# Kernel optimization log

Hardware: AMD Instinct MI355X
Metric: run time of the kernel (lower is better)

Reference implementation:

```python
import math
import jax, jax.numpy as jnp
from jax import lax

D_MODEL = 1024
BATCH = 16
SEQ = 2048
DEPTH = 2

GRID_W = 64
N_BRANCH = 4
BRANCH_W = 512
EPS = 1e-6

DN_HEADS = 4
DN_DK = 128
DN_DV = 128
DN_CONV = 5
DN_CHUNK = 64
NA_HEADS = 8
NA_DH = 64
NA_ROWS = 8
NA_COLS = 16
GA_HEADS = 4
GA_KV_HEADS = 2
GA_DH = 128
GA_BLOCK = 128
ROPE_THETA = 10000.0
ML_HEADS = 4
ML_DK = 64
ML_DV = 128
ML_CHUNK = 64

PROJ_SIZES = (
    DN_HEADS * (2 * DN_DK + DN_DV),
    2 * DN_HEADS,
    2 * DN_HEADS,
    BRANCH_W,
    3 * NA_HEADS * NA_DH,
    BRANCH_W,
    GA_HEADS * GA_DH,
    GA_KV_HEADS * GA_DH,
    GA_KV_HEADS * GA_DH,
    BRANCH_W,
    ML_HEADS * ML_DK,
    ML_HEADS * ML_DK,
    ML_HEADS * ML_DV,
    2 * ML_HEADS,
    2 * ML_HEADS,
    ML_HEADS * ML_DV,
    BRANCH_W,
    N_BRANCH * D_MODEL,
)


F32 = jnp.float32


def _rms(x, g):
    xf = x.astype(F32)
    y = xf * lax.rsqrt(jnp.mean(xf * xf, axis=-1, keepdims=True) + EPS)
    return (y * g.astype(F32)).astype(x.dtype)


def _l2n(x):
    return x * lax.rsqrt(jnp.sum(x * x, axis=-1, keepdims=True) + EPS)


def _heads(x, h):
    B, S, _ = x.shape
    return x.reshape(B, S, h, -1).transpose(0, 2, 1, 3)


def _merge_heads(x):
    B, H, S, d = x.shape
    return x.transpose(0, 2, 1, 3).reshape(B, S, H * d)


def _split(p, sizes):
    out, o = [], 0
    for s in sizes:
        out.append(p[..., o:o + s])
        o += s
    return out


def _centred_conv(x, w):
    K = w.shape[0]
    S = x.shape[1]
    pad = K // 2
    xp = jnp.pad(x, ((0, 0), (pad, pad), (0, 0)))
    out = xp[:, 0:S] * w[0]
    for j in range(1, K):
        out = out + xp[:, j:j + S] * w[j]
    return out


def _gated_delta(q, k, v, g, beta):
    B, H, S, dk = q.shape
    dv = v.shape[-1]
    C = DN_CHUNK
    N = S // C
    q = q.reshape(B, H, N, C, dk)
    k = k.reshape(B, H, N, C, dk)
    v = v.reshape(B, H, N, C, dv)
    g = g.reshape(B, H, N, C)
    beta = beta.reshape(B, H, N, C)
    gc = jnp.cumsum(g, axis=-1)
    causal = jnp.tril(jnp.ones((C, C), bool))
    strict = jnp.tril(jnp.ones((C, C), bool), -1)
    diff = gc[..., :, None] - gc[..., None, :]
    decay = jnp.where(causal, jnp.exp(jnp.where(causal, diff, 0.0)), 0.0)
    kk = jnp.einsum('bhnid,bhnjd->bhnij', k, k)
    a_mat = jnp.eye(C, dtype=q.dtype) + jnp.where(strict, beta[..., :, None] * kk * decay, 0.0)
    rhs = jnp.concatenate([v * beta[..., None], k * (beta * jnp.exp(gc))[..., None]], axis=-1)
    sol = lax.linalg.triangular_solve(a_mat, rhs, left_side=True, lower=True, unit_diagonal=True)
    u, w = sol[..., :dv], sol[..., dv:]
    qk = jnp.einsum('bhnid,bhnjd->bhnij', q, k) * decay
    q_dec = q * jnp.exp(gc)[..., None]
    k_dec = k * jnp.exp(gc[..., -1:] - gc)[..., None]
    g_tot = jnp.exp(gc[..., -1])
    xs = tuple(jnp.moveaxis(t, 2, 0) for t in (qk, q_dec, k_dec, u, w, g_tot))

    def step(state, inp):
        qk_n, qd_n, kd_n, u_n, w_n, gt_n = inp
        v_new = u_n - jnp.einsum('bhcd,bhde->bhce', w_n, state)
        o = jnp.einsum('bhcd,bhde->bhce', qd_n, state) + jnp.einsum('bhij,bhje->bhie', qk_n, v_new)
        state = state * gt_n[..., None, None] + jnp.einsum('bhcd,bhce->bhde', kd_n, v_new)
        return state, o

    s0 = jnp.zeros((B, H, dk, dv), q.dtype)
    _, o = lax.scan(step, s0, xs)
    return jnp.moveaxis(o, 0, 2).reshape(B, H, S, dv)


def _mixer_deltanet(qkv, a_pre, b_pre, z, conv_w, a_log, dt_bias, norm_g):
    B, S, _ = qkv.shape
    qkv = jax.nn.silu(_centred_conv(qkv, conv_w))
    q, k, v = _split(qkv, (DN_HEADS * DN_DK, DN_HEADS * DN_DK, DN_HEADS * DN_DV))
    q = _l2n(_heads(q, DN_HEADS).astype(F32)) * (DN_DK ** -0.5)
    k = _l2n(_heads(k, DN_HEADS).astype(F32))
    v = _heads(v, DN_HEADS).astype(F32)
    a_pre = a_pre.reshape(B, S, 2, DN_HEADS).transpose(2, 0, 3, 1).astype(F32)
    b_pre = b_pre.reshape(B, S, 2, DN_HEADS).transpose(2, 0, 3, 1).astype(F32)
    g = -jnp.exp(a_log.astype(F32))[:, None, :, None] * jax.nn.softplus(a_pre + dt_bias.astype(F32)[:, None, :, None])
    beta = jax.nn.sigmoid(b_pre)
    o_f = _gated_delta(q, k, v, g[0], beta[0])
    fl = lambda t: jnp.flip(t, axis=2)
    o_b = fl(_gated_delta(fl(q), fl(k), fl(v), fl(g[1]), fl(beta[1])))
    o = _rms(o_f + o_b, norm_g)
    return _merge_heads(o).astype(z.dtype) * jax.nn.silu(z)


def _neighbourhood_attention(q, k, v, rpb):
    B, H, S, dh = q.shape
    rows = S // GRID_W
    kr = min(NA_ROWS, rows)
    qg = q.reshape(B, H, rows, GRID_W, dh)
    kg = k.reshape(B, H, rows, GRID_W, dh)
    vg = v.reshape(B, H, rows, GRID_W, dh)
    r = jnp.arange(rows)
    r0 = jnp.clip(r - kr // 2, 0, rows - kr)
    key_rows = r0[:, None] + jnp.arange(kr)[None, :]
    kw = kg[:, :, key_rows]
    vw = vg[:, :, key_rows]
    s = jnp.einsum('bhrqd,bhrkwd->bhrqkw', qg, kw).astype(F32) * (dh ** -0.5)
    c = jnp.arange(GRID_W)
    c0 = jnp.clip(c - NA_COLS // 2, 0, GRID_W - NA_COLS)
    in_win = (c[None, :] >= c0[:, None]) & (c[None, :] < c0[:, None] + NA_COLS)
    row_off = key_rows - r[:, None] + NA_ROWS - 1
    col_off = jnp.clip(c[None, :] - c[:, None], -(NA_COLS - 1), NA_COLS - 1) + NA_COLS - 1
    bias = rpb[:, row_off[:, None, :, None], col_off[None, :, None, :]]
    s = jnp.where(in_win[:, None, :], s + bias[None].astype(F32), -jnp.inf)
    p = jax.nn.softmax(s.reshape(B, H, rows, GRID_W, kr * GRID_W), axis=-1)
    p = p.reshape(B, H, rows, GRID_W, kr, GRID_W).astype(v.dtype)
    o = jnp.einsum('bhrqkw,bhrkwd->bhrqd', p, vw)
    return o.reshape(B, H, S, dh)


def _mixer_natten(qkv, z, q_g, k_g, rpb):
    q, k, v = _split(qkv, (NA_HEADS * NA_DH,) * 3)
    q = _rms(_heads(q, NA_HEADS), q_g)
    k = _rms(_heads(k, NA_HEADS), k_g)
    v = _heads(v, NA_HEADS)
    o = _neighbourhood_attention(q, k, v, rpb)
    return _merge_heads(o) * jax.nn.silu(z)


def _rope_tables(S, dtype):
    t = jnp.arange(S)
    row = (t // GRID_W).astype(F32)
    col = (t % GRID_W).astype(F32)
    m = GA_DH // 4
    inv = ROPE_THETA ** (-jnp.arange(m, dtype=F32) / m)
    ar = row[:, None] * inv
    ac = col[:, None] * inv
    return (jnp.cos(ar).astype(dtype), jnp.sin(ar).astype(dtype),
            jnp.cos(ac).astype(dtype), jnp.sin(ac).astype(dtype))


def _rope_axis(x, cos, sin):
    m = x.shape[-1] // 2
    x1, x2 = x[..., :m], x[..., m:]
    return jnp.concatenate([x1 * cos - x2 * sin, x1 * sin + x2 * cos], axis=-1)


def _axial_rope(x, cr, sr, cc, sc):
    half = x.shape[-1] // 2
    return jnp.concatenate([_rope_axis(x[..., :half], cr, sr), _rope_axis(x[..., half:], cc, sc)], axis=-1)


def _gqa_blocked(q, k, v):
    B, Hk, G, S, dh = q.shape
    nb = S // GA_BLOCK
    qb = q.reshape(B, Hk, G, nb, GA_BLOCK, dh).transpose(3, 0, 1, 2, 4, 5)

    def one(qi):
        s = jnp.einsum('bkgqd,bksd->bkgqs', qi, k).astype(F32) * (dh ** -0.5)
        p = jax.nn.softmax(s, axis=-1).astype(v.dtype)
        return jnp.einsum('bkgqs,bksd->bkgqd', p, v)

    o = lax.map(one, qb)
    return o.transpose(1, 2, 3, 0, 4, 5).reshape(B, Hk * G, S, dh)


def _mixer_gqa(q, k, v, z, q_g, k_g, rope):
    B, S, _ = q.shape
    q = _axial_rope(_rms(_heads(q, GA_HEADS), q_g), *rope)
    k = _axial_rope(_rms(_heads(k, GA_KV_HEADS), k_g), *rope)
    v = _heads(v, GA_KV_HEADS)
    q = q.reshape(B, GA_KV_HEADS, GA_HEADS // GA_KV_HEADS, S, GA_DH)
    o = _gqa_blocked(q, k, v)
    return _merge_heads(o) * jax.nn.silu(z)


def _mlstm_chunked(q, k, v, ig, lf):
    B, H, S, dk = q.shape
    dv = v.shape[-1]
    C = ML_CHUNK
    N = S // C
    q = q.reshape(B, H, N, C, dk)
    k = k.reshape(B, H, N, C, dk)
    v = v.reshape(B, H, N, C, dv)
    ig = ig.reshape(B, H, N, C)
    bcum = jnp.cumsum(lf.reshape(B, H, N, C), axis=-1)
    xs = tuple(jnp.moveaxis(t, 2, 0) for t in (q, k, v, ig, bcum))
    causal = jnp.tril(jnp.ones((C, C), bool))

    def step(carry, inp):
        c_st, n_st, m_st = carry
        q_n, k_n, v_n, ig_n, b_n = inp
        d_log = jnp.where(causal, b_n[..., :, None] - b_n[..., None, :] + ig_n[..., None, :], -jnp.inf)
        m_inter = b_n + m_st[..., None]
        m = jnp.maximum(jnp.max(d_log, axis=-1), m_inter)
        s = jnp.einsum('bhid,bhjd->bhij', q_n, k_n) * jnp.exp(d_log - m[..., None])
        inter = jnp.exp(m_inter - m)
        numer = inter[..., None] * jnp.einsum('bhid,bhde->bhie', q_n, c_st) + jnp.einsum('bhij,bhje->bhie', s, v_n)
        denom = inter * jnp.einsum('bhid,bhd->bhi', q_n, n_st) + jnp.sum(s, axis=-1)
        h = numer / jnp.maximum(jnp.abs(denom), jnp.exp(-m))[..., None]
        b_last = b_n[..., -1]
        w_log = b_last[..., None] - b_n + ig_n
        m_new = jnp.maximum(b_last + m_st, jnp.max(w_log, axis=-1))
        dec = jnp.exp(b_last + m_st - m_new)
        wk = k_n * jnp.exp(w_log - m_new[..., None])[..., None]
        c_st = dec[..., None, None] * c_st + jnp.einsum('bhcd,bhce->bhde', wk, v_n)
        n_st = dec[..., None] * n_st + jnp.sum(wk, axis=-2)
        return (c_st, n_st, m_new), h

    init = (jnp.zeros((B, H, dk, dv), q.dtype), jnp.zeros((B, H, dk), q.dtype), jnp.zeros((B, H), q.dtype))
    _, h = lax.scan(step, init, xs)
    return jnp.moveaxis(h, 0, 2).reshape(B, H, S, dv)


def _mixer_mlstm(q, k, v, i_pre, f_pre, o_pre, z, i_bias, f_bias, norm_g):
    B, S, _ = q.shape
    q = _heads(q, ML_HEADS).astype(F32)
    k = _heads(k, ML_HEADS).astype(F32) * (ML_DK ** -0.5)
    v = _heads(v, ML_HEADS).astype(F32)
    ig = i_pre.reshape(B, S, 2, ML_HEADS).transpose(2, 0, 3, 1).astype(F32) + i_bias.astype(F32)[:, None, :, None]
    lf = jax.nn.log_sigmoid(f_pre.reshape(B, S, 2, ML_HEADS).transpose(2, 0, 3, 1).astype(F32)
                            + f_bias.astype(F32)[:, None, :, None])
# ... rest of the reference not shown
```

## Files before the change

### kernel.hip

```cpp
#include <hip/hip_runtime.h>
#include <hip/hip_cooperative_groups.h>
namespace cg = cooperative_groups;

typedef unsigned short u16;
using bf16x8 = __attribute__((ext_vector_type(8))) short;
using f32x4 = __attribute__((ext_vector_type(4))) float;
using u32x4 = __attribute__((ext_vector_type(4))) unsigned;
using u32x2 = __attribute__((ext_vector_type(2))) unsigned;

constexpr int D = 1024, SEQ = 2048, BATCH = 16, DEPTH = 2, PROJW = 11808;
constexpr int NPASS = 2, BP = BATCH / NPASS, TH = BP * SEQ;
constexpr int NW1 = 7808;
constexpr int NWIN = NW1 + 4096;
constexpr float EPS = 1e-6f;
constexpr int NCHK = BP * 4 * 32;
constexpr size_t LDS_BYTES = 73728;

struct Params {
  const float* x; const float* norm_g; const float* w_in; const float* conv_a; const float* dn_a_log;
  const float* dn_dt_bias; const float* dn_norm_g; const float* na_q_norm; const float* na_k_norm;
  const float* na_rpb; const float* ga_q_norm; const float* ga_k_norm; const float* ml_i_bias;
  const float* ml_f_bias; const float* ml_norm_g; const float* w_branch; const float* w_out;
  float* out;
  u16* WinT; u16* WbT; u16* WoT;
// ... 592 lines not shown
    float r[4];
#pragma unroll
    for (int j = 0; j < 4; j++) r[j] = cur.beta[j] * (cur.v[n][j] - cur.egc[j] * kS[n][j]);
    u32x2 o;
    o.x = pack2(r[0], r[1]);
    o.y = pack2(r[2], r[3]);
    *(u32x2*)(sRT + (n * 16 + fr) * 72 + 16 * w + fq * 4) = o;
  }
  lds_barrier();
  f32x4 vn[2];
  vn[0] = vn[1] = f32x4{0, 0, 0, 0};
#pragma unroll
  for (int ks = 0; ks < 2; ks++)
#pragma unroll
    for (int n = 0; n < 2; n++) vn[n] = MFMA(cur.ta[ks], ldfrag(sRT + (n * 16 + fr) * 72 + ks * 32 + fq * 8), vn[n]);
  f32x4 qS[2];
  qS[0] = qS[1] = f32x4{0, 0, 0, 0};
#pragma unroll
  for (int ks = 0; ks < 4; ks++) {
#pragma unroll
    for (int n = 0; n < 2; n++) qS[n] = MFMA(lt.qa[ks], ldfrag(sST + (n * 16 + fr) * 136 + ks * 32 + fq * 8), qS[n]);
  }
  dn_load_q(lt, p, bl, h, d, cnn, w, fr, fq);
#pragma unroll
  for (int n = 0; n < 2; n++) {
    u32x2 o;
    o.x = pack2(vn[n][0], vn[n][1]);
    o.y = pack2(vn[n][2], vn[n][3]);
    *(u32x2*)(sVnT + (n * 16 + fr) * 72 + 16 * w + fq * 4) = o;
  }
  lds_barrier();
  f32x4 oo[2];
  oo[0] = oo[1] = f32x4{0, 0, 0, 0};
#pragma unroll
  for (int m = 0; m < 2; m++)
#pragma unroll
    for (int n = 0; n < 2; n++) Sacc[m][n] *= cur.gtot;
#pragma unroll
  for (int ks = 0; ks < 2; ks++) {
    bf16x8 vbf[2];
#pragma unroll
    for (int n = 0; n < 2; n++) vbf[n] = ldfrag(sVnT + (n * 16 + fr) * 72 + ks * 32 + fq * 8);
#pragma unroll
    for (int n = 0; n < 2; n++) oo[n] = MFMA(lt.pa[ks], vbf[n], oo[n]);
#pragma unroll
    for (int m = 0; m < 2; m++)
#pragma unroll
      for (int n = 0; n < 2; n++) Sacc[m][n] = MFMA(lt.kd[m][ks], vbf[n], Sacc[m][n]);
  }
#pragma unroll
  for (int n = 0; n < 2; n++)
#pragma unroll
    for (int j = 0; j < 4; j++) {
      int ip = 16 * w + fq * 4 + j;
      size_t t = tbase + cb + (d ? 63 - ip : ip);
      og[t * 512 + h * 128 + sl * 32 + n * 16 + fr] = f2bf(cur.egc[j] * qS[n][j] + oo[n][j]);
    }
  dn_load_pk(lt, p, bl, h, d, cnn, w, fr, fq);
}
__device__ __forceinline__ void dn_scan_item(const Params& p, int item, char* smem) {
  const int tid = otid(), lane = tid & 63, w = tid >> 6, fr = lane & 15, fq = lane >> 4;
  const int sl = item & 3, d = (item >> 2) & 1, h = (item >> 3) & 3, bl = item >> 5;
  u16* sST = (u16*)smem;
  u16* sRT = sST + 32 * 136;
  u16* sVnT = sRT + 32 * 72;
  const size_t tbase = (size_t)bl * SEQ;
  u16* og = p.Aqkv + (size_t)d * TH * 512;
  f32x4 Sacc[2][2];
#pragma unroll
  for (int m = 0; m < 2; m++)
#pragma unroll
    for (int n = 0; n < 2; n++) Sacc[m][n] = f32x4{0, 0, 0, 0};
  DnStep sa, sb;
  DnLate lt;
  dn_load(sa, p, bl, h, d, sl, 0, w, fr, fq);
  dn_load_q(lt, p, bl, h, d, 0, w, fr, fq);
  dn_load_pk(lt, p, bl, h, d, 0, w, fr, fq);
  __syncthreads();
  for (int cn = 0; cn < 32; cn += 2) {
    dn_load(sb, p, bl, h, d, sl, cn + 1, w, fr, fq);
    dn_step(p, bl, sa, lt, Sacc, sST, sRT, sVnT, og, tbase, cn, d, h, sl, w, fr, fq);
    if (cn + 2 < 32) dn_load(sa, p, bl, h, d, sl, cn + 2, w, fr, fq);
    dn_step(p, bl, sb, lt, Sacc, sST, sRT, sVnT, og, tbase, cn + 1, d, h, sl, w, fr, fq);
  }
  __syncthreads();
}

struct MlStep { u32x4 q[2], k[2], v; };
__device__ __forceinline__ void ml_load(MlStep& s, const Params& p, size_t tbase, int h, int d, int sl, int cn,
                                        int tid) {
  const int c = d ? 31 - cn : cn, cb = c * 64;
#pragma unroll
  for (int i = 0; i < 2; i++) {
    int cidx = tid + i * 256, ip = cidx >> 3, kc = cidx & 7;
    const size_t t = tbase + cb + (d ? 63 - ip : ip);
    s.q[i] = *(const u32x4*)(p.Dqkv + t * 1024 + h * 64 + kc * 8);
    s.k[i] = *(const u32x4*)(p.Dqkv + t * 1024 + 256 + h * 64 + kc * 8);
  }
  {
    int ip = tid >> 2, kc = tid & 3;
    const size_t t = tbase + cb + (d ? 63 - ip : ip);
    s.v = *(const u32x4*)(p.Dqkv + t * 1024 + 512 + h * 128 + sl * 32 + kc * 8);
  }
}
struct MlG { float ipre, fpre; };
__device__ __forceinline__ void ml_gload(MlG& g, const Params& p, size_t tbase, int h, int d, int cn, int lane) {
  const int c = d ? 31 - cn : cn, cb = c * 64, ip = lane;
  const size_t t = tbase + cb + (d ? 63 - ip : ip);
  g.ipre = p.Sm[t * 32 + 16 + d * 4 + h];
  g.fpre = p.Sm[t * 32 + 24 + d * 4 + h];
}
__device__ __forceinline__ void ml_gates(const MlG& g, int lane, float ib, float fb, float* sG) {
  const int ip = lane;
  float ig = g.ipre + ib;
  float lf = logsigmoidf_(g.fpre + fb);
  float b = lf;
#pragma unroll
  for (int off = 1; off < 64; off <<= 1) {
    float v = __shfl_up(b, off);
    if (lane >= off) b += v;
  }
  float a = ig - b;
  float pm = a;
#pragma unroll
  for (int off = 1; off < 64; off <<= 1) {
    float v = __shfl_up(pm, off);
    if (lane >= off) pm = fmaxf(pm, v);
  }
  const float pml = __shfl(pm, 63);
  sG[ip] = a;
  sG[64 + ip] = pm;
  sG[128 + ip] = b;
  sG[192 + ip] = __expf(a - pml);
  sG[256 + ip] = 0.125f * __expf(fminf(pml - pm, 80.f));
}
struct MlCtx {
  u16 *sQ, *sK, *sKT, *sS, *sVT, *sCT;
  float* sGall;
  u16* og;
  size_t tbase;
  float ib, fb;
  int h, d, sl, tid, lane, w, fr, fq, vf;
};
__device__ __forceinline__ void ml_step(const Params& p, const MlStep& cur, const MlG& gnext, f32x4 (&Cacc)[3],
                                        float& m_st, const MlCtx& x, int cn) {
  u16 *sQ = x.sQ, *sK = x.sK, *sKT = x.sKT, *sS = x.sS, *sVT = x.sVT, *sCT = x.sCT;
  float* sGall = x.sGall;
  u16* og = x.og;
  const size_t tbase = x.tbase;
  const float ib = x.ib, fb = x.fb;
  const int h = x.h, d = x.d, sl = x.sl, tid = x.tid, lane = x.lane, w = x.w, fr = x.fr, fq = x.fq;
    const int c = d ? 31 - cn : cn;
  const int cb = c * 64;
  const float* sA = sGall + (cn & 1) * 320;
  const float* sEa = sA + 192;
  const float* sEp = sA + 256;
  const float* sPm = sA + 64;
  const float* sBv = sA + 128;
  const float pm_last = sPm[63], b_last = sBv[63];
#pragma unroll
  for (int i = 0; i < 2; i++) {
    int cidx = tid + i * 256, ip = cidx >> 3, kc = cidx & 7;
    *(u32x4*)(sQ + ip * 72 + kc * 8) = cur.q[i];
    *(u32x4*)(sK + ip * 72 + kc * 8) = cur.k[i];
    u32x4 uk = cur.k[i];
    float wsc = sEa[ip] * 0.125f;
    u16* dst = sKT + (kc * 8) * 72 + ((((ip >> 3) ^ kc) & 7) * 8) + (ip & 7);
#pragma unroll
    for (int e = 0; e < 4; e++) {
      unsigned pk = pack2(bf2f((u16)(uk[e] & 0xffff)) * wsc, __uint_as_float(uk[e] & 0xffff0000u) * wsc);
      dst[(2 * e) * 72] = (u16)(pk & 0xffff);
      dst[(2 * e + 1) * 72] = (u16)(pk >> 16);
    }
  }
  {
    int ip = tid >> 2, kc = tid & 3;
    u32x4 uv = cur.v;
    u16* dst = sVT + (kc * 8) * 72 + ((((ip >> 3) ^ kc) & 7) * 8) + (ip & 7);
#pragma unroll
    for (int e = 0; e < 4; e++) {
      dst[(2 * e) * 72] = (u16)(uv[e] & 0xffff);
      dst[(2 * e + 1) * 72] = (u16)(uv[e] >> 16);
    }
  }
#pragma unroll
  for (int n = 0; n < 3; n++) {
    u32x2 o;
    o.x = pack2(Cacc[n][0], Cacc[n][1]);
    o.y = pack2(Cacc[n][2], Cacc[n][3]);
    *(u32x2*)(sCT + (n * 16 + fr) * 72 + 16 * w + fq * 4) = o;
  }
  lds_barrier();
  if (w == 3 && cn + 1 < 32) ml_gates(gnext, lane, ib, fb, sGall + ((cn + 1) & 1) * 320);
  {
    f32x4 s1[4];
#pragma unroll
    for (int n = 0; n < 4; n++) s1[n] = f32x4{0, 0, 0, 0};
#pragma unroll
    for (int ks = 0; ks < 2; ks++) {
      bf16x8 qa = ldfrag(sQ + (16 * w + fr) * 72 + ks * 32 + fq * 8);
#pragma unroll
      for (int n = 0; n < 4; n++) s1[n] = MFMA(qa, ldfrag(sK + (n * 16 + fr) * 72 + ks * 32 + fq * 8), s1[n]);
    }
    float eaj[4], epi[4];
#pragma unroll
    for (int n = 0; n < 4; n++) eaj[n] = sEa[n * 16 + fr];
#pragma unroll
    for (int j = 0; j < 4; j++) epi[j] = sEp[16 * w + fq * 4 + j];
#pragma unroll
    for (int n = 0; n < 4; n++)
#pragma unroll
      for (int j = 0; j < 4; j++) {
        int i = 16 * w + fq * 4 + j, jj = n * 16 + fr;
        float v = s1[n][j] * eaj[n] * epi[j];
        sS[i * 72 + jj] = f2bf(jj <= i ? v : 0.f);
      }
  }
  lds_barrier();
  f32x4 qC[3], SV[3], dC[3];
#pragma unroll
  for (int n = 0; n < 3; n++) qC[n] = SV[n] = dC[n] = f32x4{0, 0, 0, 0};
#pragma unroll
  for (int ks = 0; ks < 2; ks++) {
    bf16x8 qa = ldfrag(sQ + (16 * w + fr) * 72 + ks * 32 + fq * 8);
    bf16x8 sa = ldfrag(sS + (16 * w + fr) * 72 + ks * 32 + fq * 8);
    bf16x8 ka = ldfrag(sKT + (16 * w + fr) * 72 + ((((ks * 4 + fq) ^ (2 * w + (fr >> 3))) & 7) * 8));
#pragma unroll
    for (int n = 0; n < 3; n++) {
      bf16x8 cbf = ldfrag(sCT + (n * 16 + fr) * 72 + ks * 32 + fq * 8);
      bf16x8 vbf = ldfrag(sVT + (n * 16 + fr) * 72 + ((((ks * 4 + fq) ^ (2 * n + (fr >> 3))) & 7) * 8));
      qC[n] = MFMA(qa, cbf, qC[n]);
      SV[n] = MFMA(sa, vbf, SV[n]);
      dC[n] = MFMA(ka, vbf, dC[n]);
    }
  }
#pragma unroll
  for (int j = 0; j < 4; j++) {
    int i = 16 * w + fq * 4 + j;
    float pm_i = sPm[i], b_i = sBv[i];
    float rho = __expf(fminf(0.f, pm_i - m_st)), inter = __expf(fminf(0.f, m_st - pm_i));
    float qn = qC[2][j], rs = SV[2][j];
    float denom = inter * qn + rho * rs;
    float m_i = b_i + fmaxf(pm_i, m_st);
    float dn = 1.f / fmaxf(fabsf(denom), __expf(-m_i));
    size_t t = tbase + cb + (d ? 63 - i : i);
#pragma unroll
    for (int n = 0; n < 2; n++)
      if (!(x.vf & 1)) og[t * 512 + h * 128 + sl * 32 + n * 16 + fr] = f2bf((inter * qC[n][j] + rho * SV[n][j]) * dn);
      else asm volatile("" ::"v"((inter * qC[n][j] + rho * SV[n][j]) * dn));
  }
  {
    float sig = __expf(fminf(0.f, pm_last - m_st)), dec = __expf(fminf(0.f, m_st - pm_last));
#pragma unroll
    for (int n = 0; n < 3; n++) Cacc[n] = Cacc[n] * dec + dC[n] * sig;
    m_st = b_last + fmaxf(m_st, pm_last);
  }
  lds_barrier();
}
__device__ __forceinline__ void ml_scan_item(const Params& p, int l, int item, char* smem, int vf = 0) {
  MlCtx x;
  x.vf = vf;
  x.tid = otid(); x.lane = x.tid & 63; x.w = x.tid >> 6; x.fr = x.lane & 15; x.fq = x.lane >> 4;
  x.sl = item & 3; x.d = (item >> 2) & 1; x.h = (item >> 3) & 3;
  const int bl = item >> 5;
  x.sQ = (u16*)smem;
  x.sK = x.sQ + 64 * 72;
  x.sKT = x.sK + 64 * 72;
  x.sS = x.sKT + 64 * 72;
  x.sVT = x.sS + 64 * 72;
  x.sCT = x.sVT + 48 * 72;
  x.sGall = (float*)(x.sCT + 48 * 72);
  x.tbase = (size_t)bl * SEQ;
  x.og = x.d ? p.MLhb : (p.Aqkv + (size_t)2 * TH * 512);
  x.ib = p.ml_i_bias[l * 8 + x.d * 4 + x.h];
  x.fb = p.ml_f_bias[l * 8 + x.d * 4 + x.h];
  for (int e = x.tid; e < 16 * 72; e += 256) x.sVT[32 * 72 + e] = (u16)0x3f80;
  f32x4 Cacc[3];
  Cacc[0] = Cacc[1] = Cacc[2] = f32x4{0, 0, 0, 0};
  float m_st = 0.f;
  MlStep sa, sb;
  MlG g0, g1, g2;
  ml_load(sa, p, x.tbase, x.h, x.d, x.sl, 0, x.tid);
  ml_gload(g0, p, x.tbase, x.h, x.d, 0, x.lane);
  ml_gload(g1, p, x.tbase, x.h, x.d, 1, x.lane);
  if (x.w == 0) ml_gates(g0, x.lane, x.ib, x.fb, x.sGall);
  __syncthreads();
  for (int cn = 0; cn < 32; cn += 2) {
    if (!(vf & 2) || cn == 0) { ml_load(sb, p, x.tbase, x.h, x.d, x.sl, cn + 1, x.tid);
    ml_gload(g2, p, x.tbase, x.h, x.d, min(cn + 2, 31), x.lane); }
    ml_step(p, sa, g1, Cacc, m_st, x, cn);
    if (!(vf & 2)) { if (cn + 2 < 32) ml_load(sa, p, x.tbase, x.h, x.d, x.sl, cn + 2, x.tid);
    ml_gload(g1, p, x.tbase, x.h, x.d, min(cn + 3, 31), x.lane); }
    ml_step(p, sb, g2, Cacc, m_st, x, cn + 1);
  }
  __syncthreads();
}

template <int DH, int MT, bool NA>
__device__ __forceinline__ void attn_item(const u16* __restrict__ qbase, int ldq, const u16* __restrict__ kbase, int ldkv,
                                          const u16* __restrict__ vtbase, u16* __restrict__ obase, int ldo, int nkt,
                                          float scale, int r, int r0, const float* __restrict__ rpbh, char* smem) {
  const int tid = otid(), lane = tid & 63, w = tid >> 6, fr = lane & 15, fq = lane >> 4;
  constexpr int KS = DH / 32, ND = DH / 16, CPT = DH / 32, SPR = DH / 8;
  constexpr int KB = 64 * DH * 2, VB = DH * 128;
  char* sKb = smem;
  char* sVb = smem + 2 * KB;
  bf16x8 qf[MT][KS];
#pragma unroll
  for (int m = 0; m < MT; m++)
#pragma unroll
    for (int ks = 0; ks < KS; ks++)
      qf[m][ks] = ldfrag(qbase + (size_t)(w * 16 * MT + m * 16 + fr) * ldq + ks * 32 + fq * 8);
  f32x4 O[MT][ND];
  float mrow[MT], lrow[MT];
#pragma unroll
  for (int m = 0; m < MT; m++) {
#pragma unroll
    for (int n = 0; n < ND; n++) O[m][n] = f32x4{0, 0, 0, 0};
    mrow[m] = -1e30f;
    lrow[m] = 0.f;
  }
  const int koff = (tid / SPR) * ldkv + (((tid % SPR) ^ ((tid / SPR) & (SPR - 1))) * 8);
  const int voff = (tid >> 3) * SEQ + (((tid & 7) ^ ((tid >> 3) & 7)) * 8);
  auto gload = [&](int kt) {
    const u16* kg = kbase + (size_t)kt * 64 * ldkv;
    const u16* vg = vtbase + kt * 64;
    char* kdst = sKb + (kt & 1) * KB;
    char* vdst = sVb + (kt & 1) * VB;
#pragma unroll
    for (int i = 0; i < CPT; i++) {
      __builtin_amdgcn_global_load_lds((const unsigned*)(kg + koff + i * (256 / SPR) * ldkv),
                                       (unsigned*)(kdst + (tid + i * 256) * 16), 16, 0, 0);
      __builtin_amdgcn_global_load_lds((const unsigned*)(vg + voff + i * 32 * SEQ),
                                       (unsigned*)(vdst + (tid + i * 256) * 16), 16, 0, 0);
    }
  };
  gload(0);
  for (int kt = 0; kt < nkt; kt++) {
    const char* sKc = sKb + (kt & 1) * KB;
    const char* sVc = sVb + (kt & 1) * VB;
    asm volatile("s_waitcnt vmcnt(0)" ::: "memory");
    __builtin_amdgcn_s_barrier();
    if (kt + 1 < nkt) gload(kt + 1);
    f32x4 sT[MT][4];
#pragma unroll
    for (int m = 0; m < MT; m++)
#pragma unroll
      for (int n = 0; n < 4; n++) sT[m][n] = f32x4{0, 0, 0, 0};
#pragma unroll
    for (int ks = 0; ks < KS; ks++) {
#pragma unroll
      for (int n = 0; n < 4; n++) {
        bf16x8 kb = *(const bf16x8*)(sKc + (n * 16 + fr) * (DH * 2) + (((ks * 4 + fq) ^ (fr & (SPR - 1))) * 16));
#pragma unroll
        for (int m = 0; m < MT; m++) sT[m][n] = MFMA(kb, qf[m][ks], sT[m][n]);
      }
    }
    bf16x8 pb[MT][2];
#pragma unroll
    for (int m = 0; m < MT; m++) {
      float mx = -1e30f;
#pragma unroll
      for (int n = 0; n < 4; n++)
#pragma unroll
        for (int j = 0; j < 4; j++) {
          float v = sT[m][n][j];
          if (NA) {
            int cq = w * 16 * MT + m * 16 + fr, kc = n * 16 + fq * 4 + j;
            int c0 = min(max(cq - 8, 0), 48);
            bool ok = (kc >= c0) && (kc < c0 + 16);
            v = ok ? fmaf(rpbh[(r0 + kt - r + 7) * 31 + (kc - cq + 15)], 1.4426950408889634f, v) : -1e30f;
          }
          sT[m][n][j] = v;
          mx = fmaxf(mx, v);
        }
      mx = fmaxf(mx, __shfl_xor(mx, 16));
      mx = fmaxf(mx, __shfl_xor(mx, 32));
      const bool moved = mx > mrow[m] + 8.f;
      const float mnew = moved ? mx : mrow[m];
      if (__any(moved)) {
        float alpha = __builtin_amdgcn_exp2f(mrow[m] - mnew);
        lrow[m] *= alpha;
#pragma unroll
        for (int n = 0; n < ND; n++) O[m][n] *= alpha;
        mrow[m] = mnew;
      }
      float sum = 0.f;
#pragma unroll
      for (int n = 0; n < 4; n++)
#pragma unroll
        for (int j = 0; j < 4; j++) {
          float pv = __builtin_amdgcn_exp2f(sT[m][n][j] - mnew);
          sT[m][n][j] = pv;
          sum += pv;
        }
      sum += __shfl_xor(sum, 16);
      sum += __shfl_xor(sum, 32);
      lrow[m] += sum;
#pragma unroll
      for (int t = 0; t < 2; t++) {
        u32x4 pk;
        pk[0] = pack2(sT[m][2 * t][0], sT[m][2 * t][1]);
        pk[1] = pack2(sT[m][2 * t][2], sT[m][2 * t][3]);
        pk[2] = pack2(sT[m][2 * t + 1][0], sT[m][2 * t + 1][1]);
        pk[3] = pack2(sT[m][2 * t + 1][2], sT[m][2 * t + 1][3]);
        pb[m][t] = __builtin_bit_cast(bf16x8, pk);
      }
    }
#pragma unroll
    for (int t = 0; t < 2; t++) {
#pragma unroll
      for (int n = 0; n < ND; n++) {
        const char* vrow = sVc + (n * 16 + fr) * 128 + (fq & 1) * 8;
        u32x2 lo = *(const u32x2*)(vrow + (((4 * t + (fq >> 1)) ^ (fr & 7)) * 16));
        u32x2 hi = *(const u32x2*)(vrow + (((4 * t + 2 + (fq >> 1)) ^ (fr & 7)) * 16));
        u32x4 va = {lo[0], lo[1], hi[0], hi[1]};
        bf16x8 vaf = __builtin_bit_cast(bf16x8, va);
#pragma unroll
        for (int m = 0; m < MT; m++) O[m][n] = MFMA(vaf, pb[m][t], O[m][n]);
      }
    }
  }
  __builtin_amdgcn_s_barrier();
  const int tid2 = otid(), w2 = tid2 >> 6, fr2 = tid2 & 15, fq2 = (tid2 >> 4) & 3;
#pragma unroll
  for (int m = 0; m < MT; m++) {
    float il = 1.f / lrow[m];
    int row = w2 * 16 * MT + m * 16 + fr2;
#pragma unroll
    for (int n = 0; n < ND; n++) {
      u32x2* dp = (u32x2*)(obase + (size_t)row * ldo + n * 16 + fq2 * 4);
      u32x2 zz = *dp, o;
      o.x = pack2(O[m][n][0] * il * bf2f((u16)(zz.x & 0xffff)), O[m][n][1] * il * __uint_as_float(zz.x & 0xffff0000u));
      o.y = pack2(O[m][n][2] * il * bf2f((u16)(zz.y & 0xffff)), O[m][n][3] * il * __uint_as_float(zz.y & 0xffff0000u));
      *dp = o;
    }
  }
}

constexpr int N_DN = BP * 4 * 2 * 4, N_ML = N_DN, N_GA = BP * 4 * 16, N_NA = BP * 8 * 32;
__device__ __forceinline__ void phase_M(const Params& p, int l, int* ctr, char* smem) {
  const int xcd = blockIdx.x & 7;
  volatile LAS int* s_item_p = ((volatile LAS int*)&g_xb_words) + 2;
  constexpr int Q_DN = N_DN / 8, Q_ML = N_ML / 8, Q_GA = N_GA / 8, Q_NA = N_NA / 8;
  for (;;) {
    if (threadIdx.x == 0) *s_item_p = atomicAdd(ctr + xcd, 1);
    __syncthreads();
    int q = *s_item_p;
    __syncthreads();
    if (q >= Q_DN + Q_ML + Q_GA + Q_NA) break;
    if (q < Q_DN) q = q;
    else if (q < Q_DN + Q_GA / 2) q = Q_DN + Q_ML + (q - Q_DN);
    else if (q < Q_DN + Q_GA / 2 + Q_ML) q = Q_DN + (q - Q_DN - Q_GA / 2);
    else if (q < Q_DN + Q_ML + Q_GA) q = Q_DN + Q_ML + Q_GA / 2 + (q - Q_DN - Q_GA / 2 - Q_ML);
    if (q < Q_DN) {
      dn_scan_item(p, ((q >> 2) * 8 + xcd) * 4 + (q & 3), smem);
    } else if (q < Q_DN + Q_ML) {
      int u = q - Q_DN;
      ml_scan_item(p, l, ((u >> 2) * 8 + xcd) * 4 + (u & 3), smem);
    } else if (q < Q_DN + Q_ML + Q_GA) {
      int u = q - Q_DN - Q_ML;
      int grp = (u >> 5) * 8 + xcd, bl = grp >> 1, kvh = grp & 1, v = u & 31, hq = kvh * 2 + (v >> 4), qb = v & 15;
      u16* base = p.Cqkv + (size_t)bl * SEQ * 768;
      attn_item<128, 2, false>(base + (size_t)qb * 128 * 768 + hq * 128, 768, base + 512 + kvh * 128, 768,
                               p.VtC + (size_t)(bl * 2 + kvh) * 128 * SEQ,
                               p.Z + ((size_t)bl * SEQ + qb * 128) * 2560 + 1024 + hq * 128, 2560, 32, 0.08838834764831845f, 0, 0,
                               nullptr, smem);
    } else {
      int u = q - Q_DN - Q_ML - Q_GA;
      int grp = (u >> 5) * 8 + xcd, bl = grp >> 3, h = grp & 7, r = u & 31;
      int r0 = min(max(r - 4, 0), 24);
      u16* base = p.Bqkv + (size_t)bl * SEQ * 1024;
      attn_item<64, 1, true>(base + (size_t)r * 64 * 1024 + h * 64, 1024, base + (size_t)r0 * 64 * 1024 + 512 + h * 64, 1024,
                             p.VtB + (size_t)(bl * 8 + h) * 64 * SEQ + r0 * 64,
                             p.Z + ((size_t)bl * SEQ + r * 64) * 2560 + 512 + h * 64, 2560, 8, 0.125f, r, r0,
                             p.na_rpb + ((size_t)l * 8 + h) * 15 * 31, smem);
    }
  }
}

__device__ __forceinline__ void phase_F1(const Params& p, int l) {
  const int tid_ = otid(), lane = tid_ & 63, gw = blockIdx.x * 4 + (tid_ >> 6), nw = gridDim.x * 4;
  const u16* of = p.Aqkv;
  const u16* ob = p.Aqkv + (size_t)TH * 512;
  const u16* hf = p.Aqkv + (size_t)2 * TH * 512;
  const u16* hb = p.MLhb;
  for (int t = gw; t < TH; t += nw) {
    u16* z = p.Z + (size_t)t * 2560;
    const int e0 = lane * 8;
    float y[8];
    {
      u32x4 a = *(const u32x4*)(of + (size_t)t * 512 + e0), b = *(const u32x4*)(ob + (size_t)t * 512 + e0);
      u32x4 zz = *(const u32x4*)(z + e0);
      const u16 *pa = (const u16*)&a, *pb = (const u16*)&b, *pz = (const u16*)&zz;
      float ss = 0.f;
#pragma unroll
      for (int e = 0; e < 8; e++) { y[e] = bf2f(pa[e]) + bf2f(pb[e]); ss += y[e] * y[e]; }
      ss = grp16_sum(ss);
      float sc = rsqrtf(ss * (1.f / 128.f) + EPS);
      u32x4 ov;
      u16* o = (u16*)&ov;
#pragma unroll
      for (int e = 0; e < 8; e++) o[e] = f2bf(y[e] * sc * p.dn_norm_g[l * 128 + ((e0 + e) & 127)] * bf2f(pz[e]));
      *(u32x4*)(z + e0) = ov;
    }
    {
      u32x4 a = *(const u32x4*)(hf + (size_t)t * 512 + e0), b = *(const u32x4*)(hb + (size_t)t * 512 + e0);
      u32x4 zz = *(const u32x4*)(z + 1536 + e0), oz = *(const u32x4*)(z + 2048 + e0);
      const u16 *pa = (const u16*)&a, *pb = (const u16*)&b, *pz = (const u16*)&zz, *po = (const u16*)&oz;
      float ss = 0.f;
#pragma unroll
      for (int e = 0; e < 8; e++) { y[e] = bf2f(pa[e]) + bf2f(pb[e]); ss += y[e] * y[e]; }
      ss = grp16_sum(ss);
      float sc = rsqrtf(ss * (1.f / 128.f) + EPS);
      u32x4 ov;
      u16* o = (u16*)&ov;
#pragma unroll
      for (int e = 0; e < 8; e++)
        o[e] = f2bf(y[e] * sc * p.ml_norm_g[l * 128 + ((e0 + e) & 127)] * bf2f(pz[e]) * bf2f(po[e]));
      *(u32x4*)(z + 1536 + e0) = ov;
    }
  }
}

__device__ __forceinline__ void phase_F3(const Params& p, int l, char* smem) {
  const int tid = otid(), lane = tid & 63, w = tid >> 6, wm = w >> 1, wn = w & 1, fr = lane & 15, fq = lane >> 4;
  const u16* Wg = p.WinT + ((size_t)l * NWIN + NW1) * D;
  const u16* Wb = p.WbT + (size_t)l * 4 * D * 512;
  u16* merged = p.qkvc;
  constexpr int NT = 8, MTL = TH / 128;
  for (int id = blockIdx.x; id < NT * MTL; id += gridDim.x) {
    int mt, nt;
    tile_of(id, NT * MTL, NT, mt, nt);
    f32x4 accm[4][4];
    ZERO_ACC2(accm, 4, 4);
    for (int n = 0; n < 4; n++) {
      u32x2 gpk[4][4];
      {
        f32x4 accg[4][4];
        ZERO_ACC2(accg, 4, 4);
        gemm_dma<4, 4, true>(accg, p.hbuf + (size_t)mt * 128 * D, D, Wg + ((size_t)n * 1024 + nt * 128) * D, D, D, smem);
#pragma unroll
        for (int m = 0; m < 4; m++)
#pragma unroll
          for (int nn = 0; nn < 4; nn++) {
            float g0 = fmaxf(sigmoidf_(accg[m][nn][0]), 1e-6f), g1 = fmaxf(sigmoidf_(accg[m][nn][1]), 1e-6f);
            float g2 = fmaxf(sigmoidf_(accg[m][nn][2]), 1e-6f), g3 = fmaxf(sigmoidf_(accg[m][nn][3]), 1e-6f);
            gpk[m][nn].x = pack2(g0, g1);
            gpk[m][nn].y = pack2(g2, g3);
            accm[m][nn][0] = accm[m][nn][0] / bf2f((u16)(gpk[m][nn].x & 0xffff));
            accm[m][nn][1] = accm[m][nn][1] / bf2f((u16)(gpk[m][nn].x >> 16));
            accm[m][nn][2] = accm[m][nn][2] / bf2f((u16)(gpk[m][nn].y & 0xffff));
            accm[m][nn][3] = accm[m][nn][3] / bf2f((u16)(gpk[m][nn].y >> 16));
          }
      }
      gemm_dma<4, 4, true>(accm, p.Z + (size_t)mt * 128 * 2560 + n * 512, 2560, Wb + ((size_t)n * 1024 + nt * 128) * 512,
                           512, 512, smem);
#pragma unroll
      for (int m = 0; m < 4; m++)
#pragma unroll
        for (int nn = 0; nn < 4; nn++) {
          accm[m][nn][0] *= bf2f((u16)(gpk[m][nn].x & 0xffff));
          accm[m][nn][1] *= bf2f((u16)(gpk[m][nn].x >> 16));
          accm[m][nn][2] *= bf2f((u16)(gpk[m][nn].y & 0xffff));
          accm[m][nn][3] *= bf2f((u16)(gpk[m][nn].y >> 16));
        }
    }
    {
      const int te = otid(), fr = te & 15, fq = (te >> 4) & 3, wm = te >> 7, wn = (te >> 6) & 1;
#pragma unroll
      for (int m = 0; m < 4; m++)
#pragma unroll
        for (int nn = 0; nn < 4; nn++) {
          const int row = mt * 128 + wm * 64 + m * 16 + fr, col0 = nt * 128 + wn * 64 + nn * 16 + fq * 4;
          u32x2 o;
          o.x = pack2(accm[m][nn][0], accm[m][nn][1]);
          o.y = pack2(accm[m][nn][2], accm[m][nn][3]);
          *(u32x2*)(merged + (size_t)row * D + col0) = o;
        }
    }
  }
}

__device__ __forceinline__ void phase_F4(const Params& p, int l, const float* __restrict__ xin,
                                         float* __restrict__ xout, char* smem) {
  const int tid = otid(), lane = tid & 63, w = tid >> 6, wm = w >> 1, wn = w & 1, fr = lane & 15, fq = lane >> 4;
  const u16* Wo = p.WoT + (size_t)l * D * D;
  const u16* merged = p.qkvc;
  constexpr int NT = 8, MTL = TH / 256;
  for (int id = blockIdx.x; id < NT * MTL; id += gridDim.x) {
    int mt, nt;
    tile_of(id, NT * MTL, NT, mt, nt);
    f32x4 acc[8][4];
    ZERO_ACC2(acc, 8, 4);
    gemm_dma<8, 4, true>(acc, merged + (size_t)mt * 256 * D, D, Wo + (size_t)nt * 128 * D, D, D, smem);
    {
      const int te = otid(), fr = te & 15, fq = (te >> 4) & 3, wm = te >> 7, wn = (te >> 6) & 1;
#pragma unroll
      for (int m = 0; m < 8; m++)
#pragma unroll
        for (int nn = 0; nn < 4; nn++) {
          const size_t off = (size_t)(mt * 256 + wm * 128 + m * 16 + fr) * D + nt * 128 + wn * 64 + nn * 16 + fq * 4;
          f32x4 xi = *(const f32x4*)(xin + off);
          *(f32x4*)(xout + off) = xi + acc[m][nn];
        }
    }
  }
}

#define XB_TMO 128
#define XB_XCNT(j) (256 + 64 * (j))
#define XB_XSUB(j) (1280 + 64 * (j))
#define XB_XGEN(j) (2304 + 64 * (j))
#define XB_TOP 3328
#define XB_TOPGEN 3392
#define XCD_BAR_WORDS 3456
#define XB_SPIN_CAP (1u << 20)
__device__ __forceinline__ unsigned xb_ld(unsigned* p) { return __hip_atomic_load(p, __ATOMIC_RELAXED, __HIP_MEMORY_SCOPE_AGENT); }
__device__ __forceinline__ unsigned xb_add(unsigned* p, unsigned v) {
  return __hip_atomic_fetch_add(p, v, __ATOMIC_RELAXED, __HIP_MEMORY_SCOPE_AGENT);
}
__device__ __forceinline__ unsigned xb_xcc_id() { return (unsigned)__builtin_amdgcn_s_getreg((3 << 11) | 20) & 0xFu; }
#define XB_SPIN(cond, bar)                                                      \
  do {                                                                          \
    unsigned _sp = 0;                                                           \
    while (cond) {                                                              \
      __builtin_amdgcn_s_sleep(1);                                              \
      if ((++_sp & 255u) == 0u) {                                               \
        if (xb_ld(&(bar)[XB_TMO])) break;                                       \
        if (_sp > XB_SPIN_CAP) { atomicAdd(&(bar)[XB_TMO], 1u); break; }        \
      }                                                                         \
    }                                                                           \
  } while (0)
struct XcdBarrier { unsigned* bar; };
__device__ __forceinline__ XcdBarrier xcd_barrier_post(unsigned* bar) {
  XcdBarrier b; b.bar = bar;
  if (threadIdx.x == 0) (void)xb_add(&bar[XB_XCNT(xb_xcc_id())], 1u);
  return b;
}
__device__ __forceinline__ void xcd_barrier_complete(unsigned* bar, unsigned x, unsigned& nloc, unsigned& nx) {
  const unsigned G = gridDim.x * gridDim.y * gridDim.z;
  unsigned sum, cnt, mine, sp = 0u;
  for (;;) {
    sum = 0u; cnt = 0u; mine = 0u;
#pragma unroll
    for (unsigned j = 0; j < 16; ++j) {
      const unsigned c = xb_ld(&bar[XB_XCNT(j)]);
      sum += c; cnt += (c > 0u) ? 1u : 0u; mine = (j == x) ? c : mine;
    }
    if (sum == G) break;
    __builtin_amdgcn_s_sleep(1);
    if ((++sp & 255u) == 0u) {
      if (xb_ld(&bar[XB_TMO])) break;
      if (sp > XB_SPIN_CAP) { atomicAdd(&bar[XB_TMO], 1u); break; }
    }
  }
  nloc = mine > 0u ? mine : 1u; nx = cnt > 0u ? cnt : 1u;
}
__device__ __forceinline__ void xcd_barrier(const XcdBarrier& b) {
  asm volatile("s_waitcnt vmcnt(0)" ::: "memory");
  __syncthreads();
  if (threadIdx.x == 0) {
    unsigned* bar = b.bar;
    __builtin_amdgcn_s_waitcnt(0);
    volatile LAS unsigned* st = (volatile LAS unsigned*)&g_xb_words;
    const unsigned bx = xb_xcc_id();
    unsigned nloc = st[0], nx = st[1];
    if (nloc == 0u) { xcd_barrier_complete(bar, bx, nloc, nx); st[0] = nloc; st[1] = nx; }
    const unsigned old = xb_add(&bar[XB_XSUB(bx)], 1u);
    const unsigned gen = old / nloc;
    if (old + 1u == (gen + 1u) * nloc) {
      __builtin_amdgcn_fence(__ATOMIC_RELEASE, "agent");
      asm volatile("s_waitcnt vmcnt(0)" ::: "memory");
      const unsigned og = xb_add(&bar[XB_TOP], 1u);
      const unsigned tg = og / nx;
      if (og + 1u == (tg + 1u) * nx) xb_add(&bar[XB_TOPGEN], 1u);
      else XB_SPIN(xb_ld(&bar[XB_TOPGEN]) == tg, bar);
      __builtin_amdgcn_fence(__ATOMIC_ACQUIRE, "agent");
      xb_add(&bar[XB_XGEN(bx)], 1u);
      asm volatile("s_waitcnt vmcnt(0)" ::: "memory");
    } else {
      XB_SPIN(xb_ld(&bar[XB_XGEN(bx)]) == gen, bar);
      __builtin_amdgcn_fence(__ATOMIC_ACQUIRE, "agent");
      asm volatile("s_waitcnt vmcnt(0)" ::: "memory");
    }
  }
  __syncthreads();
}

__global__ void __launch_bounds__(256, 2) mega(Params p) {
  cg::grid_group grid = cg::this_grid();
  extern __shared__ __attribute__((aligned(16))) char smem[];
  if (threadIdx.x == 0) g_xb_words = make_uint4(0u, 0u, 0u, 0u);
  __syncthreads();
  XcdBarrier xb = xcd_barrier_post(p.bar);
  if (p.use_cg) grid.sync();
#ifndef DUP
#define DUP 0
#endif
  phase_W(p, smem);
  phase_R(p.x, p.norm_g, p.hbuf);
  xcd_barrier(xb);
  for (int l = 0; l < DEPTH; l++) {
    for (int ps = 0; ps < NPASS; ps++) {
      const float* xin = (l == 0 ? p.x : p.out) + (size_t)ps * TH * D;
      float* xout = p.out + (size_t)ps * TH * D;
      phase_G1(p, l, smem);
      xcd_barrier(xb);
      phase_P2(p, l, smem);
      xcd_barrier(xb);
      phase_M(p, l, p.ctr + (l * NPASS + ps) * 8, smem);
      xcd_barrier(xb);
      phase_F1(p, l);
      xcd_barrier(xb);
      phase_F3(p, l, smem);
      xcd_barrier(xb);
      phase_F4(p, l, xin, xout, smem);
      {
        const int ps2 = (ps + 1 == NPASS) ? 0 : ps + 1, l2 = (ps + 1 == NPASS) ? l + 1 : l;
        if (l2 < DEPTH) phase_R((l2 == 0 ? p.x : p.out) + (size_t)ps2 * TH * D, p.norm_g + l2 * D, p.hbuf);
      }
      xcd_barrier(xb);
    }
  }
}

extern "C" void kernel_launch(void* const* d_in, const int* in_sizes, int n_in, void* d_out, int out_size,
                              void* d_ws, size_t ws_size, hipStream_t stream) {
  static int grid_blocks = 0;
  if (!grid_blocks) {
    (void)hipFuncSetAttribute((const void*)mega, hipFuncAttributeMaxDynamicSharedMemorySize, (int)LDS_BYTES);
    int dev = 0, cus = 0, per_cu = 0;
    (void)hipGetDevice(&dev);
    (void)hipDeviceGetAttribute(&cus, hipDeviceAttributeMultiprocessorCount, dev);
    (void)hipOccupancyMaxActiveBlocksPerMultiprocessor(&per_cu, mega, 256, LDS_BYTES);
    if (per_cu > 2) per_cu = 2;
    grid_blocks = cus * per_cu;
  }
  Params p{};
  const float* const* in = (const float* const*)d_in;
  p.x = in[0]; p.norm_g = in[1]; p.w_in = in[2]; p.conv_a = in[3]; p.dn_a_log = in[4]; p.dn_dt_bias = in[5];
  p.dn_norm_g = in[6]; p.na_q_norm = in[7]; p.na_k_norm = in[8]; p.na_rpb = in[9]; p.ga_q_norm = in[10];
  p.ga_k_norm = in[11]; p.ml_i_bias = in[12]; p.ml_f_bias = in[13]; p.ml_norm_g = in[14]; p.w_branch = in[15];
  p.w_out = in[16];
  p.out = (float*)d_out;
  char* ws = (char*)d_ws;
  size_t off = 0;
  auto take = [&](size_t bytes) { char* r = ws + off; off += (bytes + 255) & ~(size_t)255; return r; };
  p.ctr = (int*)take(1024);
  p.bar = (unsigned*)take(XCD_BAR_WORDS * 4);
  p.use_cg = 0; p.pad = 0;
  p.WinT = (u16*)take((size_t)DEPTH * NWIN * D * 2);
  p.WbT = (u16*)take((size_t)DEPTH * 4 * D * 512 * 2);
  p.WoT = (u16*)take((size_t)DEPTH * D * D * 2);
  p.hbuf = (u16*)take((size_t)TH * D * 2);
  p.Aqkv = (u16*)take((size_t)TH * 1536 * 2);
  p.Bqkv = (u16*)take((size_t)TH * 1024 * 2);
  p.Cqkv = (u16*)take((size_t)TH * 768 * 2);
  p.Dqkv = (u16*)take((size_t)TH * 1024 * 2);
  p.Z = (u16*)take((size_t)TH * 2560 * 2);
  p.Sm = (float*)take((size_t)TH * 32 * 4);
  p.qkvc = (u16*)take((size_t)TH * 1536 * 2);
  p.TP = (u16*)take((size_t)NCHK * 2 * 2 * 4096 * 2);
  p.KdT = (u16*)take((size_t)NCHK * 2 * 8192 * 2);
  p.vecs = (float*)take((size_t)NCHK * 2 * 144 * 4);
  p.MLhb = (u16*)take((size_t)TH * 512 * 2);
  p.Bo = (u16*)take((size_t)TH * 512 * 2);
  p.Co = (u16*)take((size_t)TH * 512 * 2);
  p.VtB = (u16*)take((size_t)TH * 512 * 2);
  p.VtC = (u16*)take((size_t)TH * 256 * 2);
  if (off > ws_size) return;
  (void)hipMemsetAsync(p.ctr, 0, 1024 + ((XCD_BAR_WORDS * 4 + 255) & ~255), stream);
  void* args[] = {&p};
  (void)hipLaunchCooperativeKernel((void*)mega, dim3(grid_blocks), dim3(256), args, LDS_BYTES, stream);
}
```

Baseline: 5.040 ms.

## Restrict neighbourhood-attention key tiles per wave and add phase-duplication timing hooks

In neighbourhood attention, each wave now computes scores only for the 32-column key window its query rows can reach, instead of all 64 key columns. This halves the QK and PV MFMA work and the softmax work for that path. The V fragment addressing is recomputed for the shifted key offset. It also moves the RMSNorm phase out of the tail of F4 into its own barrier-separated step before G1, which adds a grid barrier per pass, and adds DUP-gated duplicate-phase hooks for timing experiments.

```diff
diff --git a/kernel.hip b/kernel.hip
--- a/kernel.hip
+++ b/kernel.hip
@@ -918,6 +918,8 @@
                                           float scale, int r, int r0, const float* __restrict__ rpbh, char* smem) {
   const int tid = otid(), lane = tid & 63, w = tid >> 6, fr = lane & 15, fq = lane >> 4;
   constexpr int KS = DH / 32, ND = DH / 16, CPT = DH / 32, SPR = DH / 8;
+  constexpr int NKT = NA ? 2 : 4, NTS = NA ? 1 : 2;
+  const int kw = NA ? min(max(16 * w - 8, 0), 32) : 0;
   constexpr int KB = 64 * DH * 2, VB = DH * 128;
   char* sKb = smem;
   char* sVb = smem + 2 * KB;
@@ -958,31 +960,32 @@
     asm volatile("s_waitcnt vmcnt(0)" ::: "memory");
     __builtin_amdgcn_s_barrier();
     if (kt + 1 < nkt) gload(kt + 1);
-    f32x4 sT[MT][4];
+    f32x4 sT[MT][NKT];
 #pragma unroll
     for (int m = 0; m < MT; m++)
 #pragma unroll
-      for (int n = 0; n < 4; n++) sT[m][n] = f32x4{0, 0, 0, 0};
+      for (int n = 0; n < NKT; n++) sT[m][n] = f32x4{0, 0, 0, 0};
 #pragma unroll
     for (int ks = 0; ks < KS; ks++) {
 #pragma unroll
-      for (int n = 0; n < 4; n++) {
-        bf16x8 kb = *(const bf16x8*)(sKc + (n * 16 + fr) * (DH * 2) + (((ks * 4 + fq) ^ (fr & (SPR - 1))) * 16));
+      for (int n = 0; n < NKT; n++) {
+        const int krow = kw + n * 16 + fr;
+        bf16x8 kb = *(const bf16x8*)(sKc + krow * (DH * 2) + (((ks * 4 + fq) ^ (krow & (SPR - 1))) * 16));
 #pragma unroll
         for (int m = 0; m < MT; m++) sT[m][n] = MFMA(kb, qf[m][ks], sT[m][n]);
       }
     }
-    bf16x8 pb[MT][2];
+    bf16x8 pb[MT][NTS];
 #pragma unroll
     for (int m = 0; m < MT; m++) {
       float mx = -1e30f;
 #pragma unroll
-      for (int n = 0; n < 4; n++)
+      for (int n = 0; n < NKT; n++)
 #pragma unroll
         for (int j = 0; j < 4; j++) {
           float v = sT[m][n][j];
           if (NA) {
-            int cq = w * 16 * MT + m * 16 + fr, kc = n * 16 + fq * 4 + j;
+            int cq = w * 16 * MT + m * 16 + fr, kc = kw + n * 16 + fq * 4 + j;
             int c0 = min(max(cq - 8, 0), 48);
             bool ok = (kc >= c0) && (kc < c0 + 16);
             v = ok ? fmaf(rpbh[(r0 + kt - r + 7) * 31 + (kc - cq + 15)], 1.4426950408889634f, v) : -1e30f;
@@ -1003,7 +1006,7 @@
       }
       float sum = 0.f;
 #pragma unroll
-      for (int n = 0; n < 4; n++)
+      for (int n = 0; n < NKT; n++)
 #pragma unroll
         for (int j = 0; j < 4; j++) {
           float pv = __builtin_amdgcn_exp2f(sT[m][n][j] - mnew);
@@ -1014,7 +1017,7 @@
       sum += __shfl_xor(sum, 32);
       lrow[m] += sum;
 #pragma unroll
-      for (int t = 0; t < 2; t++) {
+      for (int t = 0; t < NTS; t++) {
         u32x4 pk;
         pk[0] = pack2(sT[m][2 * t][0], sT[m][2 * t][1]);
         pk[1] = pack2(sT[m][2 * t][2], sT[m][2 * t][3]);
@@ -1024,12 +1027,13 @@
       }
     }
 #pragma unroll
-    for (int t = 0; t < 2; t++) {
+    for (int t = 0; t < NTS; t++) {
 #pragma unroll
       for (int n = 0; n < ND; n++) {
-        const char* vrow = sVc + (n * 16 + fr) * 128 + (fq & 1) * 8;
-        u32x2 lo = *(const u32x2*)(vrow + (((4 * t + (fq >> 1)) ^ (fr & 7)) * 16));
-        u32x2 hi = *(const u32x2*)(vrow + (((4 * t + 2 + (fq >> 1)) ^ (fr & 7)) * 16));
+        const int k0 = kw + 32 * t + fq * 4;
+        const char* vrow = sVc + (n * 16 + fr) * 128 + (k0 & 7) * 2;
+        u32x2 lo = *(const u32x2*)(vrow + ((((k0 >> 3)) ^ (fr & 7)) & 7) * 16);
+        u32x2 hi = *(const u32x2*)(vrow + ((((k0 >> 3) + 2) ^ (fr & 7)) & 7) * 16);
         u32x4 va = {lo[0], lo[1], hi[0], hi[1]};
         bf16x8 vaf = __builtin_bit_cast(bf16x8, va);
 #pragma unroll
@@ -1315,27 +1319,40 @@
 #define DUP 0
 #endif
   phase_W(p, smem);
-  phase_R(p.x, p.norm_g, p.hbuf);
   xcd_barrier(xb);
+  if (DUP == 6) { phase_W(p, smem); xcd_barrier(xb); }
   for (int l = 0; l < DEPTH; l++) {
     for (int ps = 0; ps < NPASS; ps++) {
       const float* xin = (l == 0 ? p.x : p.out) + (size_t)ps * TH * D;
       float* xout = p.out + (size_t)ps * TH * D;
+      phase_R(xin, p.norm_g + l * D, p.hbuf);
+      xcd_barrier(xb);
+      if (DUP == 9) { phase_R(xin, p.norm_g + l * D, p.hbuf); xcd_barrier(xb); }
+      if (DUP == 10) { xcd_barrier(xb); xcd_barrier(xb); xcd_barrier(xb); xcd_barrier(xb); xcd_barrier(xb); xcd_barrier(xb); xcd_barrier(xb); xcd_barrier(xb); }
       phase_G1(p, l, smem);
       xcd_barrier(xb);
+      if (DUP == 1) { phase_G1(p, l, smem); xcd_barrier(xb); }
       phase_P2(p, l, smem);
       xcd_barrier(xb);
+      if (DUP == 4) { for (int item = blockIdx.x; item < NCHK; item += gridDim.x) dn_prep_item(p, l, item, smem); xcd_barrier(xb); }
+      if (DUP >= 80 && DUP < 90) { for (int it = blockIdx.x; it < N_ML; it += gridDim.x) ml_scan_item(p, l, it, smem, DUP - 80); xcd_barrier(xb); }
       phase_M(p, l, p.ctr + (l * NPASS + ps) * 8, smem);
       xcd_barrier(xb);
+      if (DUP == 3) { phase_M(p, l, p.ctr + 64 + (l * NPASS + ps) * 8, smem); xcd_barrier(xb); }
+      if (DUP == 7) { for (int it = blockIdx.x; it < N_DN; it += gridDim.x) dn_scan_item(p, it, smem); xcd_barrier(xb); }
+      if (DUP == 8) { for (int it = blockIdx.x; it < N_ML; it += gridDim.x) ml_scan_item(p, l, it, smem); xcd_barrier(xb); }
+      if (DUP == 5) {
+        for (int it = blockIdx.x; it < N_DN + N_ML; it += gridDim.x) {
+          if (it < N_DN) dn_scan_item(p, it, smem); else ml_scan_item(p, l, it - N_DN, smem);
+        }
+        xcd_barrier(xb);
+      }
       phase_F1(p, l);
       xcd_barrier(xb);
       phase_F3(p, l, smem);
       xcd_barrier(xb);
+      if (DUP == 2) { phase_F3(p, l, smem); xcd_barrier(xb); }
       phase_F4(p, l, xin, xout, smem);
-      {
-        const int ps2 = (ps + 1 == NPASS) ? 0 : ps + 1, l2 = (ps + 1 == NPASS) ? l + 1 : l;
-        if (l2 < DEPTH) phase_R((l2 == 0 ? p.x : p.out) + (size_t)ps2 * TH * D, p.norm_g + l2 * D, p.hbuf);
-      }
       xcd_barrier(xb);
     }
   }
```

After: 4.921 ms. 1.02x faster.
